# Kernel optimization log

Measured on AMD Instinct MI355X. Metric: run time of the kernel, lower is better.

The kernel has to match this reference:

```python
import math
import jax, jax.numpy as jnp
from jax import lax

D_MODEL = 1024
BATCH = 4
SEQ = 4096
DEPTH = 2

CHUNK = 64
EPS = 1e-6
D_MIX = D_MODEL
CONV_K = 4

SSD_HEADS = 8
SSD_HEAD_DIM = 64
SSD_DIM = SSD_HEADS * SSD_HEAD_DIM
SSD_GROUPS = 2
SSD_STATE = 128
SSD_CONV_DIM = SSD_DIM + 2 * SSD_GROUPS * SSD_STATE

ATT_HEADS = 4
ATT_KV_HEADS = 2
ATT_HEAD_DIM = 64
ATT_DIM = ATT_HEADS * ATT_HEAD_DIM
ATT_KV_DIM = ATT_KV_HEADS * ATT_HEAD_DIM
WINDOW = 128
WIN_CHUNKS = WINDOW // CHUNK

GDN_HEADS = 4
GDN_HEAD_K = 64
GDN_HEAD_V = 64
GDN_KDIM = GDN_HEADS * GDN_HEAD_K
GDN_DIM = GDN_HEADS * GDN_HEAD_V
GDN_CONV_DIM = 2 * GDN_KDIM + GDN_DIM

FF = ((8 * D_MODEL // 3 + 255) // 256) * 256

IN_SIZES = (ATT_DIM, ATT_KV_DIM, ATT_KV_DIM,
            SSD_DIM, SSD_CONV_DIM, SSD_HEADS,
            GDN_CONV_DIM, GDN_DIM, GDN_HEADS, GDN_HEADS)
IN_COLS = sum(IN_SIZES)


def _offsets(sizes):
    out, acc = [], 0
    for s in sizes[:-1]:
        acc += s
        out.append(acc)
    return out


def rmsnorm(x, w):
    xf = x.astype(jnp.float32)
    y = xf * lax.rsqrt(jnp.mean(xf * xf, axis=-1, keepdims=True) + EPS)
    return (y * w.astype(jnp.float32)).astype(x.dtype)


def l2norm(x):
    return x * lax.rsqrt(jnp.sum(x * x, axis=-1, keepdims=True) + EPS)


def causal_dwconv(x, w, b=None):
    k = w.shape[0]
    t = x.shape[1]
    xp = jnp.pad(x, ((0, 0), (k - 1, 0), (0, 0)))
    y = xp[:, 0:t] * w[0]
    for i in range(1, k):
        y = y + xp[:, i:i + t] * w[i]
    if b is not None:
        y = y + b
    return y


def alibi_slopes(n):
    return 2.0 ** (-8.0 * jnp.arange(1, n + 1, dtype=jnp.float32) / n)


def lower_exp_diff(cs):
    n = cs.shape[-1]
    tril = jnp.tril(jnp.ones((n, n), dtype=bool))
    diff = cs[..., :, None] - cs[..., None, :]
    return jnp.where(tril, jnp.exp(jnp.where(tril, diff, 0.0)), 0.0)


def swa_sink_alibi(q, k, v, sinks):
    bsz, t = q.shape[0], q.shape[1]
    nc = t // CHUNK
    grp = ATT_HEADS // ATT_KV_HEADS
    band = (WIN_CHUNKS + 1) * CHUNK
    qc = q.reshape(bsz, nc, CHUNK, ATT_KV_HEADS, grp, ATT_HEAD_DIM)
    padw = ((0, 0), (WIN_CHUNKS * CHUNK, 0), (0, 0))
    kp = jnp.pad(k, padw).reshape(bsz, nc + WIN_CHUNKS, CHUNK, ATT_KV_HEADS, ATT_HEAD_DIM)
    vp = jnp.pad(v, padw).reshape(bsz, nc + WIN_CHUNKS, CHUNK, ATT_KV_HEADS, ATT_HEAD_DIM)
    kb = jnp.concatenate([kp[:, j:j + nc] for j in range(WIN_CHUNKS + 1)], axis=2)
    vb = jnp.concatenate([vp[:, j:j + nc] for j in range(WIN_CHUNKS + 1)], axis=2)
    s = jnp.einsum('bcikgd,bcjkd->bckgij', qc, kb).astype(jnp.float32) * (ATT_HEAD_DIM ** -0.5)
    qi = jnp.arange(CHUNK)[:, None]
    kj = jnp.arange(band)[None, :]
    dist = jnp.abs(qi + WIN_CHUNKS * CHUNK - kj).astype(jnp.float32)
    slopes = alibi_slopes(ATT_HEADS).reshape(ATT_KV_HEADS, grp)
    s = s - slopes[:, :, None, None] * dist
    key_chunk = jnp.arange(nc)[:, None] - WIN_CHUNKS + (jnp.arange(band) // CHUNK)[None, :]
    valid = key_chunk >= 0
    s = jnp.where(valid[None, :, None, None, None, :], s, -jnp.inf)
    sink = jnp.broadcast_to(sinks.astype(jnp.float32).reshape(1, 1, ATT_KV_HEADS, grp, 1, 1),
                            s.shape[:-1] + (1,))
    p = jax.nn.softmax(jnp.concatenate([s, sink], axis=-1), axis=-1)[..., :band]
    o = jnp.einsum('bckgij,bcjkd->bcikgd', p.astype(v.dtype), vb)
    return o.reshape(bsz, t, ATT_DIM)


def ssd_mixer(z, xbc, dt, conv_w, conv_b, dt_bias, a_log, d_skip, norm_w):
    bsz, t = xbc.shape[0], xbc.shape[1]
    nc = t // CHUNK
    hpg = SSD_HEADS // SSD_GROUPS
    xbc = jax.nn.silu(causal_dwconv(xbc, conv_w, conv_b)).astype(jnp.float32)
    xs, bm, cm = jnp.split(xbc, [SSD_DIM, SSD_DIM + SSD_GROUPS * SSD_STATE], axis=-1)
    xs = xs.reshape(bsz, t, SSD_HEADS, SSD_HEAD_DIM)
    bm = jnp.repeat(bm.reshape(bsz, t, SSD_GROUPS, SSD_STATE), hpg, axis=2)
    cm = jnp.repeat(cm.reshape(bsz, t, SSD_GROUPS, SSD_STATE), hpg, axis=2)
    dt = jax.nn.softplus(dt.astype(jnp.float32) + dt_bias.astype(jnp.float32))
    a = -jnp.exp(a_log.astype(jnp.float32))
    xc = (xs * dt[..., None]).reshape(bsz, nc, CHUNK, SSD_HEADS, SSD_HEAD_DIM)
    bc = bm.reshape(bsz, nc, CHUNK, SSD_HEADS, SSD_STATE)
    cc = cm.reshape(bsz, nc, CHUNK, SSD_HEADS, SSD_STATE)
    da = (dt * a).reshape(bsz, nc, CHUNK, SSD_HEADS).transpose(0, 3, 1, 2)
    a_cs = jnp.cumsum(da, axis=-1)
    lmat = lower_exp_diff(a_cs)
    scores = jnp.einsum('bclhn,bcshn->bhcls', cc, bc) * lmat
    y_diag = jnp.einsum('bhcls,bcshp->bclhp', scores, xc)
    decay_states = jnp.exp(a_cs[..., -1:] - a_cs)
    chunk_states = jnp.einsum('bclhn,bhcl,bclhp->bchpn', bc, decay_states, xc)
    chunk_decay = jnp.exp(a_cs[..., -1])

    def step(state, inp):
        new, dec = inp
        return state * dec[..., None, None] + new, state

    init = jnp.zeros((bsz, SSD_HEADS, SSD_HEAD_DIM, SSD_STATE), jnp.float32)
    _, prev = lax.scan(step, init, (chunk_states.transpose(1, 0, 2, 3, 4),
                                    chunk_decay.transpose(2, 0, 1)))
    prev = prev.transpose(1, 0, 2, 3, 4)
    y_off = jnp.einsum('bclhn,bchpn,bhcl->bclhp', cc, prev, jnp.exp(a_cs))
    y = (y_diag + y_off).reshape(bsz, t, SSD_HEADS, SSD_HEAD_DIM) + xs * d_skip.astype(jnp.float32)[:, None]
    g = y.reshape(bsz, t, SSD_DIM) * jax.nn.silu(z.astype(jnp.float32))
    g = g.reshape(bsz, t, SSD_GROUPS, SSD_DIM // SSD_GROUPS)
    g = g * lax.rsqrt(jnp.mean(g * g, axis=-1, keepdims=True) + EPS)
    return (g.reshape(bsz, t, SSD_DIM) * norm_w.astype(jnp.float32)).astype(z.dtype)


def gdn_mixer(qkv, z, b, a, conv_w, dt_bias, a_log, norm_w):
    bsz, t = qkv.shape[0], qkv.shape[1]
    nc = t // CHUNK
    qkv = jax.nn.silu(causal_dwconv(qkv, conv_w)).astype(jnp.float32)
    q, k, v = jnp.split(qkv, [GDN_KDIM, 2 * GDN_KDIM], axis=-1)
    q = l2norm(q.reshape(bsz, t, GDN_HEADS, GDN_HEAD_K)) * (GDN_HEAD_K ** -0.5)
    k = l2norm(k.reshape(bsz, t, GDN_HEADS, GDN_HEAD_K))
    v = v.reshape(bsz, t, GDN_HEADS, GDN_HEAD_V)
    beta = jax.nn.sigmoid(b.astype(jnp.float32))
    g = -jnp.exp(a_log.astype(jnp.float32)) * jax.nn.softplus(a.astype(jnp.float32) + dt_bias.astype(jnp.float32))

    def chunks(u):
        return u.reshape(bsz, nc, CHUNK, GDN_HEADS, u.shape[-1]).transpose(0, 3, 1, 2, 4)

    qc, kc, vc = chunks(q), chunks(k), chunks(v)
    betac = beta.reshape(bsz, nc, CHUNK, GDN_HEADS).transpose(0, 3, 1, 2)
    gc = jnp.cumsum(g.reshape(bsz, nc, CHUNK, GDN_HEADS).transpose(0, 3, 1, 2), axis=-1)
    decay = lower_exp_diff(gc)
    kbeta = kc * betac[..., None]
    strict = jnp.tril(jnp.einsum('bhcid,bhcjd->bhcij', kbeta, kc) * decay, -1)
    rhs = jnp.concatenate([vc * betac[..., None], kbeta * jnp.exp(gc)[..., None]], axis=-1)
    sol = lax.linalg.triangular_solve(strict, rhs, left_side=True, lower=True, unit_diagonal=True)
    u, w = jnp.split(sol, [GDN_HEAD_V], axis=-1)
    qk = jnp.einsum('bhcid,bhcjd->bhcij', qc, kc) * decay

    def step(state, inp):
        q_i, k_i, u_i, w_i, qk_i, g_i = inp
        v_new = u_i - jnp.einsum('bhld,bhde->bhle', w_i, state)
        o = (jnp.einsum('bhld,bhde->bhle', q_i * jnp.exp(g_i)[..., None], state)
             + jnp.einsum('bhls,bhse->bhle', qk_i, v_new))
        g_last = g_i[..., -1]
        state = (state * jnp.exp(g_last)[..., None, None]
                 + jnp.einsum('bhld,bhle->bhde', k_i * jnp.exp(g_last[..., None] - g_i)[..., None], v_new))
        return state, o

    xs = tuple(jnp.moveaxis(u_, 2, 0) for u_ in (qc, kc, u, w, qk, gc))
    init = jnp.zeros((bsz, GDN_HEADS, GDN_HEAD_K, GDN_HEAD_V), jnp.float32)
    _, o = lax.scan(step, init, xs)
    o = o.transpose(1, 0, 3, 2, 4).reshape(bsz, t, GDN_HEADS, GDN_HEAD_V)
    o = o * lax.rsqrt(jnp.mean(o * o, axis=-1, keepdims=True) + EPS) * norm_w.astype(jnp.float32)
    o = o * jax.nn.silu(z.astype(jnp.float32).reshape(bsz, t, GDN_HEADS, GDN_HEAD_V))
    return o.reshape(bsz, t, GDN_DIM).astype(z.dtype)


def setup_inputs(seed: int = 0) -> dict:
    key = jax.random.key(seed)
    ks = jax.random.split(key, 24)
    L = DEPTH

    def nrm(k, shape, scale):
        return jax.random.normal(k, shape, jnp.float32) * scale

    def gain(k, shape):
        return 1.0 + 0.05 * jax.random.normal(k, shape, jnp.float32)

    def dt_bias_init(k, shape):
        u = jax.random.uniform(k, shape, jnp.float32, math.log(1e-3), math.log(1e-1))
        dtv = jnp.exp(u)
        return dtv + jnp.log(-jnp.expm1(-dtv))

    def a_log_init(k, shape):
        return jnp.log(jax.random.uniform(k, shape, jnp.float32, 1.0, 16.0))

    return {
        "x": nrm(ks[0], (BATCH, SEQ, D_MODEL), 1.0),
        "pre_mix_norm": gain(ks[1], (L, D_MODEL)),
        "post_mix_norm": gain(ks[2], (L, D_MODEL)),
        "pre_ffn_norm": gain(ks[3], (L, D_MODEL)),
        "post_ffn_norm": gain(ks[4], (L, D_MODEL)),
        "w_in": nrm(ks[5], (L, D_MODEL, IN_COLS), D_MODEL ** -0.5),
        "w_out": nrm(ks[6], (L, D_MIX, D_MODEL), D_MIX ** -0.5),
        "attn_sinks": nrm(ks[7], (L, ATT_HEADS), 0.5),
        "ssd_conv_w": nrm(ks[8], (L, CONV_K, SSD_CONV_DIM), CONV_K ** -0.5),
        "ssd_conv_b": nrm(ks[9], (L, SSD_CONV_DIM), 0.01),
        "ssd_dt_bias": dt_bias_init(ks[10], (L, SSD_HEADS)),
        "ssd_A_log": a_log_init(ks[11], (L, SSD_HEADS)),
        "ssd_D": 1.0 + 0.1 * jax.random.normal(ks[12], (L, SSD_HEADS), jnp.float32),
        "ssd_norm_w": gain(ks[13], (L, SSD_DIM)),
        "gdn_conv_w": nrm(ks[14], (L, CONV_K, GDN_CONV_DIM), CONV_K ** -0.5),
        "gdn_dt_bias": dt_bias_init(ks[15], (L, GDN_HEADS)),
        "gdn_A_log": a_log_init(ks[16], (L, GDN_HEADS)),
        "gdn_norm_w": gain(ks[17], (L, GDN_HEAD_V)),
        "ffn_w_gate": nrm(ks[18], (L, D_MODEL, FF), D_MODEL ** -0.5),
        "ffn_w_up": nrm(ks[19], (L, D_MODEL, FF), D_MODEL ** -0.5),
        "ffn_w_down": nrm(ks[20], (L, FF, D_MODEL), FF ** -0.5),
    }


def reference(x, pre_mix_norm, post_mix_norm, pre_ffn_norm, post_ffn_norm, w_in, w_out,
              attn_sinks, ssd_conv_w, ssd_conv_b, ssd_dt_bias, ssd_A_log, ssd_D, ssd_norm_w,
              gdn_conv_w, gdn_dt_bias, gdn_A_log, gdn_norm_w, ffn_w_gate, ffn_w_up, ffn_w_down):
    offs = _offsets(IN_SIZES)
# ... rest of the reference not shown
```

## Files before the change

### kernel.hip

```cpp
#include <hip/hip_runtime.h>
#include <hip/hip_cooperative_groups.h>
#include <cstdio>
#include <cstdint>
namespace cg = cooperative_groups;
namespace pg8 {
#define PG8_LAS __attribute__((address_space(3)))
typedef unsigned short bf16_t;
typedef short bf16x8 __attribute__((ext_vector_type(8)));
typedef float f32x4 __attribute__((ext_vector_type(4)));
typedef unsigned u32x4 __attribute__((ext_vector_type(4)));
constexpr int BM = 256, BK = 64, HALF = 128, HTB = HALF * BK * 2  , STAGE_BYTES = 8 * HTB, NXCD = 8, WGM = 8;

__host__ __device__ __forceinline__ int lds_byte(int r, int c) { const int st = (r >> 4) * 2 + (c >> 5), rr = r & 15, cc = c & 31, ob = rr * 64 + cc * 2; return st * 1024 + (ob ^ (((ob >> 9) & 1) << 5)); }
__host__ __device__ __forceinline__ void stage_rc(int b, int& R, int& C) { const int st = b / 1024, sb = b % 1024, swz = sb ^ (((sb >> 9) & 1) << 5); R = (st >> 1) * 16 + swz / 64; C = (st & 1) * 32 + (swz % 64) / 2; }
__host__ __device__ __forceinline__ int perm32(int rho) { const int n = rho >> 4, i = rho & 15; return 8 * (i >> 2) + 4 * n + (i & 3); }

struct Unit { int pm, pn; };
struct Gemm { const bf16_t* A; const bf16_t* Bt; int M, N, K; };

struct StaticOrder {
    int nM, nN, nwg, G, c;
    __host__ __device__ void init(int M, int N, int G_, int c_) { nM = M / BM; nN = N / BM; nwg = nM * nN; G = G_; c = c_; }
    __host__ __device__ bool next(int i, Unit& u) const {
        const long L = (long)i * G + c; if (L >= nwg) return false;
// ... 138 lines not shown
            PG8_BAR; PG8_WAIT_L(0); PG8_MMA(0, 1, At, B1); PG8_BAR;
            PG8_LDA(At, 1, 1); PG8_STAGE(PG8_SA(1, 0), a3, voffA);
            PG8_BAR; PG8_WAIT_L(0); PG8_MMA(1, 0, At, B0); PG8_BAR; PG8_SCHED;
            PG8_STAGE(PG8_SB(1, 1), b3 + hstep, voffB);
            PG8_WAIT_V(6); PG8_BAR; PG8_MMA(1, 1, At, B1); PG8_BAR;
            }
        }
        if constexpr (ALIGN_EPI) { if (wr == 0) PG8_BAR; }
        if constexpr (!Epi::AFTER_DRAIN) { E(acc, cur, wr, wc, fr, fq); S.done(cur); }
        if (!has_next) break;
#pragma unroll
        for (int a = 0; a < 2; ++a)
#pragma unroll
            for (int b = 0; b < 2; ++b)
#pragma unroll
                for (int m = 0; m < 4; ++m)
#pragma unroll
                    for (int n = 0; n < 2; ++n) acc[a][b][m][n] = (f32x4){0.f, 0.f, 0.f, 0.f};
        cur = nxt; cA = nA; cB = nB; ++ui;
        if constexpr (ALIGN_EPI) { if (wr == 1) PG8_BAR; }
    }
    PG8_WAIT_V(0);
    if constexpr (!ALIGN_EPI) { if (wr == 0) PG8_BAR; }
    PG8_BAR;
    if constexpr (Epi::AFTER_DRAIN) { E.fused(acc, cur, wr, wc, fr, fq, lds, wid, lane); S.done(cur); }
#undef PG8_SA
#undef PG8_SB
#undef PG8_STAGE
#undef PG8_LDA
#undef PG8_LDB
#undef PG8_MMA
#undef PG8_WAIT_V
#undef PG8_WAIT_L
#undef PG8_BAR
#undef PG8_SCHED
}
}
constexpr int BATCH = 4, SEQ = 4096, DM = 1024, NCH = 64, CH = 64, MTOK = BATCH * SEQ, DEPTH = 2;
constexpr int NPROJ = 3072, IN_COLS = 3088, FF = 2816;
constexpr float EPS = 1e-6f;
constexpr size_t MiB = 1u << 20;
constexpr size_t WS_SMALL = 1 * MiB, WS_ACS = 2 * MiB, WS_CDEC = 2 * MiB + 512 * 1024, WS_EGL = 2 * MiB + 768 * 1024;
constexpr size_t WS_WIN = 3 * MiB, WS_WOUT = 9 * MiB, WS_WGU = 11 * MiB, WS_WDN = 22 * MiB;
constexpr size_t WS_XN = 28 * MiB;
constexpr size_t WS_GU = 28 * MiB, WS_GW = 36 * MiB, WS_GQE = 44 * MiB, WS_GQK = 52 * MiB, WS_GKDT = 244 * MiB;
constexpr size_t WS_PROJ = 60 * MiB, WS_H = 60 * MiB;
constexpr size_t WS_MIX = 156 * MiB;
constexpr size_t WS_STATES = 188 * MiB, WS_YPART = 220 * MiB, WS_CCONV = 236 * MiB, WS_TMP = 188 * MiB;
constexpr size_t WS_END = 252 * MiB;
constexpr int LDS_BYTES = 147456;
#ifndef REP_C
#define REP_C 1
#endif
#ifndef REP_ATT
#define REP_ATT 1
#endif
#ifndef RG_CONV
#define RG_CONV 1
#endif
#ifndef RG_KK
#define RG_KK 1
#endif
#ifndef RG_SOLVE
#define RG_SOLVE 1
#endif
#ifndef REP_C1
#define REP_C1 1
#endif
#ifndef REP_C2
#define REP_C2 1
#endif
#ifndef REP_D
#define REP_D 1
#endif
#ifndef REP_E
#define REP_E 1
#endif

#define LAS __attribute__((address_space(3)))
#define DEV __device__ __forceinline__
typedef unsigned short bf16;
typedef short bf16x8 __attribute__((ext_vector_type(8)));
typedef float f32x4 __attribute__((ext_vector_type(4)));
typedef unsigned u32x4 __attribute__((ext_vector_type(4)));
typedef unsigned u32x2 __attribute__((ext_vector_type(2)));

DEV unsigned f2bf(float f) { unsigned u = __builtin_bit_cast(unsigned, f); return (u + 0x7fffu + ((u >> 16) & 1u)) >> 16; }
DEV unsigned pk2(float lo, float hi) { return f2bf(lo) | (f2bf(hi) << 16); }
DEV float bf2f(unsigned b) { return __builtin_bit_cast(float, b << 16); }
DEV float bflo(unsigned w) { return __builtin_bit_cast(float, w << 16); }
DEV float bfhi(unsigned w) { return __builtin_bit_cast(float, w & 0xffff0000u); }
DEV float silu(float x) { return x * __builtin_amdgcn_rcpf(1.0f + __expf(-x)); }
DEV float softplus(float x) { return fmaxf(x, 0.f) + log1pf(expf(-fabsf(x))); }
template <int CTRL> DEV float dpp_f(float v) { return __builtin_bit_cast(float, __builtin_amdgcn_update_dpp(0, __builtin_bit_cast(int, v), CTRL, 0xF, 0xF, true)); }
DEV float red4_sum(float v) { v += dpp_f<0xB1>(v); v += dpp_f<0x4E>(v); return v; }
DEV float red8_sum(float v) { v = red4_sum(v); v += dpp_f<0x141>(v); return v; }
DEV float red16_sum(float v) { v = red8_sum(v); v += dpp_f<0x140>(v); return v; }
DEV float red16_max(float v) { v = fmaxf(v, dpp_f<0xB1>(v)); v = fmaxf(v, dpp_f<0x4E>(v)); v = fmaxf(v, dpp_f<0x141>(v)); v = fmaxf(v, dpp_f<0x140>(v)); return v; }
DEV float rdlane(float v, int l) { return __builtin_bit_cast(float, __builtin_amdgcn_readlane(__builtin_bit_cast(int, v), l)); }
DEV float wave_sum(float v) { v = red16_sum(v); return (rdlane(v, 0) + rdlane(v, 16)) + (rdlane(v, 32) + rdlane(v, 48)); }
DEV float wave_incl_scan(float v, int lane) {
    v += dpp_f<0x111>(v); v += dpp_f<0x112>(v); v += dpp_f<0x114>(v); v += dpp_f<0x118>(v);
    const float t0 = rdlane(v, 15), t1 = rdlane(v, 31), t2 = rdlane(v, 47);
    const int r = lane >> 4;
    return v + (r > 0 ? t0 : 0.f) + (r > 1 ? t1 : 0.f) + (r > 2 ? t2 : 0.f);
}
DEV float frcp(float x) { return __builtin_amdgcn_rcpf(x); }
DEV f32x4 mma_tile(const LAS bf16* A, int lda, const LAS bf16* B, int ldb, int K, int lane, f32x4 acc) {
    const LAS bf16* ap = A + (lane & 15) * lda + (lane >> 4) * 8;
    const LAS bf16* bp = B + (lane & 15) * ldb + (lane >> 4) * 8;
    for (int k = 0; k < K; k += 32) {
        const bf16x8 a = *(const LAS bf16x8*)(ap + k), b = *(const LAS bf16x8*)(bp + k);
        acc = __builtin_amdgcn_mfma_f32_16x16x32_bf16(a, b, acc, 0, 0, 0);
    }
    return acc;
}

struct Params {
    const float *x, *pre_mix, *post_mix, *pre_ffn, *post_ffn, *w_in, *w_out, *sinks, *sconv_w, *sconv_b, *sdt_bias, *sA_log, *sD, *snorm_w,
                *gconv_w, *gdt_bias, *gA_log, *gnorm_w, *w_gate, *w_up, *w_down;
    float* out; unsigned char* ws;
};

DEV void tr_item(const float* W, int ldw, int col0, bf16* WT, int K, int drow0, int rs, LAS float* scr, int kb, int nb, int lane) {
    const int k0 = 64 * kb, n0 = 32 * nb;
#pragma unroll 8
    for (int i = 0; i < 32; ++i) { const int kk = 2 * i + (lane >> 5); scr[kk * 33 + (lane & 31)] = W[(size_t)(k0 + kk) * ldw + col0 + n0 + (lane & 31)]; }
    asm volatile("s_waitcnt lgkmcnt(0)" ::: "memory");
    const int c = lane & 7;
#pragma unroll
    for (int j = 0; j < 4; ++j) { const int n = (lane >> 3) + 8 * j; const LAS float* s = scr + (8 * c) * 33 + n;
        u32x4 o; o.x = pk2(s[0 * 33], s[1 * 33]); o.y = pk2(s[2 * 33], s[3 * 33]); o.z = pk2(s[4 * 33], s[5 * 33]); o.w = pk2(s[6 * 33], s[7 * 33]);
        *(u32x4*)(WT + (size_t)(drow0 + (n0 + n) * rs) * K + k0 + 8 * c) = o; }
    asm volatile("s_waitcnt lgkmcnt(0)" ::: "memory");
}
DEV void convert_weights(const Params& p, int l, LAS unsigned char* lds, int gw, int NGW, int wave, int lane) {
    LAS float* scr = (LAS float*)(lds + wave * 8448);
    const float* win = p.w_in + (size_t)l * DM * IN_COLS; const float* wout = p.w_out + (size_t)l * DM * DM;
    const float* wg = p.w_gate + (size_t)l * DM * FF; const float* wu = p.w_up + (size_t)l * DM * FF; const float* wd = p.w_down + (size_t)l * FF * DM;
    bf16* WIN = (bf16*)(p.ws + WS_WIN); bf16* WOUT = (bf16*)(p.ws + WS_WOUT); bf16* WGU = (bf16*)(p.ws + WS_WGU); bf16* WDN = (bf16*)(p.ws + WS_WDN);
    constexpr int I_IN = 16 * 96, I_OUT = 16 * 32, I_G = 16 * 88, I_D = 44 * 32;
// ... 232 lines not shown
                    acc = __builtin_amdgcn_mfma_f32_16x16x32_bf16(bfr, xf[k], acc, 0, 0, 0); }
                u32x2 o; o.x = pk2(acc[0], acc[1]); o.y = pk2(acc[2], acc[3]);
                *(u32x2*)(STATES + ((((size_t)b * NCH + c) * 8 + hh) * 64 + pt * 16 + (lane & 15)) * 128 + nt * 16 + (lane >> 4) * 4) = o; } }
    }
    __syncthreads();
}
DEV void ssd_scan_all(const Params& p, int bx, LAS unsigned char* lds, int tid) {
    asm volatile("" : "+v"(tid));
    bf16* STATES = (bf16*)(p.ws + WS_STATES); const float* CDEC = (const float*)(p.ws + WS_CDEC);
    LAS float* decS = (LAS float*)lds;
    const int idx = bx * 512 + tid, b = idx >> 15, rem = idx & 32767, hh = rem >> 12, pn2 = rem & 4095;
    if (tid < 64) decS[tid] = CDEC[((size_t)b * NCH + tid) * 8 + hh];
    unsigned* base = (unsigned*)(STATES + ((size_t)b * NCH * 8 + hh) * 8192) + pn2;
    unsigned nw[NCH];
#pragma unroll
    for (int c = 0; c < NCH; ++c) nw[c] = base[(size_t)c * 8 * 4096];
    __syncthreads();
    float s0 = 0.f, s1 = 0.f;
#pragma unroll
    for (int c = 0; c < NCH; ++c) { const float d = decS[c];
        base[(size_t)c * 8 * 4096] = pk2(s0, s1);
        s0 = s0 * d + bflo(nw[c]); s1 = s1 * d + bfhi(nw[c]); }
    __syncthreads();
}
DEV void ssd_p3_unit(const Params& p, int l, int u, LAS unsigned char* lds, int tid) {
    asm volatile("" : "+v"(tid));
    const int b = u >> 7, c = (u >> 1) & 63, g = u & 1, wave = tid >> 6, lane = tid & 63;
    const bf16* PROJ = (const bf16*)(p.ws + WS_PROJ); const float* ACS = (const float*)(p.ws + WS_ACS);
    const bf16* STATES = (const bf16*)(p.ws + WS_STATES); const bf16* YPART = (const bf16*)(p.ws + WS_YPART); const bf16* CCONV = (const bf16*)(p.ws + WS_CCONV);
    bf16* MIX = (bf16*)(p.ws + WS_MIX);
    LAS bf16* Cm = (LAS bf16*)lds;
    LAS bf16* Prev = Cm + 64 * 136;
    LAS float* Gb = (LAS float*)Prev;
    LAS float* acsS = (LAS float*)(Prev + 4 * 64 * 136);
    const size_t t0 = (size_t)b * SEQ + (size_t)c * CH;
    const int h = wave >> 1, hh = g * 4 + h;
    u32x4 rc[2], rp[8]; u32x2 ry[8], rz[8]; float racs = 0.f;
#pragma unroll
    for (int k = 0; k < 2; ++k) { const int idx = tid + k * 512, r = idx >> 4, v = idx & 15; rc[k] = *(const u32x4*)(CCONV + (t0 + r) * 256 + g * 128 + v * 8); }
#pragma unroll
    for (int k = 0; k < 8; ++k) { const int idx = tid + k * 512, hq = idx >> 10, r = (idx >> 4) & 63, v = idx & 15;
        rp[k] = *(const u32x4*)(STATES + ((((size_t)b * NCH + c) * 8 + g * 4 + hq) * 64 + r) * 128 + v * 8); }
    if (tid < 256) racs = ACS[(t0 + (tid & 63)) * 8 + g * 4 + (tid >> 6)];
#pragma unroll
    for (int ti = 0; ti < 8; ++ti) { const int tt = (wave & 1) * 8 + ti, mt = tt >> 2, nt = tt & 3, lr = mt * 16 + (lane & 15), p0 = nt * 16 + (lane >> 4) * 4;
        ry[ti] = *(const u32x2*)(YPART + (t0 + lr) * 512 + hh * 64 + p0); rz[ti] = *(const u32x2*)(PROJ + (t0 + lr) * NPROJ + 512 + hh * 64 + p0); }
#pragma unroll
    for (int k = 0; k < 2; ++k) { const int idx = tid + k * 512, r = idx >> 4, v = idx & 15; *(LAS u32x4*)(Cm + r * 136 + v * 8) = rc[k]; }
#pragma unroll
    for (int k = 0; k < 8; ++k) { const int idx = tid + k * 512, hq = idx >> 10, r = (idx >> 4) & 63, v = idx & 15; *(LAS u32x4*)(Prev + hq * 64 * 136 + r * 136 + v * 8) = rp[k]; }
    if (tid < 256) acsS[tid] = racs;
    __syncthreads();
    f32x4 acc[8];
#pragma unroll
    for (int ti = 0; ti < 8; ++ti) { const int tt = (wave & 1) * 8 + ti, mt = tt >> 2, nt = tt & 3;
        acc[ti] = mma_tile(Prev + h * 64 * 136 + nt * 16 * 136, 136, Cm + mt * 16 * 136, 136, 128, lane, (f32x4){0.f, 0.f, 0.f, 0.f}); }
    __syncthreads();
#pragma unroll
    for (int ti = 0; ti < 8; ++ti) { const int tt = (wave & 1) * 8 + ti, mt = tt >> 2, nt = tt & 3, lr = mt * 16 + (lane & 15), p0 = nt * 16 + (lane >> 4) * 4;
        const float ea = __expf(acsS[h * 64 + lr]);
        f32x4 gv;
        gv.x = (bflo(ry[ti].x) + ea * acc[ti][0]) * silu(bflo(rz[ti].x)); gv.y = (bfhi(ry[ti].x) + ea * acc[ti][1]) * silu(bfhi(rz[ti].x));
        gv.z = (bflo(ry[ti].y) + ea * acc[ti][2]) * silu(bflo(rz[ti].y)); gv.w = (bfhi(ry[ti].y) + ea * acc[ti][3]) * silu(bfhi(rz[ti].y));
        *(LAS f32x4*)(Gb + lr * 260 + h * 64 + p0) = gv; }
    __syncthreads();
    {
        const int lr = tid >> 3, part = tid & 7;
        const f32x4* nwp = (const f32x4*)(p.snorm_w + (size_t)l * 512 + g * 256 + part * 32);
        f32x4 nw[8], v[8]; float ss = 0.f;
#pragma unroll
        for (int k = 0; k < 8; ++k) nw[k] = nwp[k];
#pragma unroll
        for (int k = 0; k < 8; ++k) { v[k] = *(const LAS f32x4*)(Gb + lr * 260 + part * 32 + k * 4); ss += (v[k].x * v[k].x + v[k].y * v[k].y) + (v[k].z * v[k].z + v[k].w * v[k].w); }
        ss = red8_sum(ss);
        const float rstd = rsqrtf(ss * (1.0f / 256.0f) + EPS);
        bf16* dst = MIX + (t0 + lr) * DM + 256 + g * 256 + part * 32;
#pragma unroll
        for (int k = 0; k < 4; ++k) { const f32x4 a = v[2 * k] * rstd * nw[2 * k], bq = v[2 * k + 1] * rstd * nw[2 * k + 1];
            u32x4 o; o.x = pk2(a.x, a.y); o.y = pk2(a.z, a.w); o.z = pk2(bq.x, bq.y); o.w = pk2(bq.z, bq.w);
            *(u32x4*)(dst + 8 * k) = o; }
    }
    __syncthreads();
}

DEV void gdn_pre_unit(const Params& p, int l, int u, LAS unsigned char* lds, int tid) {
    asm volatile("" : "+v"(tid));
    const int b = u >> 8, c = (u >> 2) & 63, hg = u & 3, wave = tid >> 6, lane = tid & 63;
    const int ub = (b * 4 + hg) * 64 + c;
    const bf16* PROJ = (const bf16*)(p.ws + WS_PROJ); const float* SMALL = (const float*)(p.ws + WS_SMALL);
    bf16* GU = (bf16*)(p.ws + WS_GU) + (size_t)ub * 4096; bf16* GW = (bf16*)(p.ws + WS_GW) + (size_t)ub * 4096; bf16* GQE = (bf16*)(p.ws + WS_GQE) + (size_t)ub * 4096;
    bf16* GQK = (bf16*)(p.ws + WS_GQK) + (size_t)ub * 4096; bf16* GKDT = (bf16*)(p.ws + WS_GKDT) + (size_t)ub * 4096; float* EGL = (float*)(p.ws + WS_EGL);
    LAS bf16* Raw = (LAS bf16*)lds;
    LAS float* Xn = (LAS float*)lds;
    LAS float* Qs = (LAS float*)(lds + 25728);
    LAS float* Ks = Qs + 64 * 65;
    LAS float* Vs = Ks + 64 * 65;
    LAS float* Am = Vs + 64 * 65;
    LAS float* betaS = Am + 64 * 64;
    LAS float* gcS = betaS + 64;
    LAS float* scwS = gcS + 64;
    LAS float* egS = scwS + 64;
    LAS float* kdS = egS + 64;
    LAS float* R = kdS + 64;
    LAS float* At = R + 64 * 128;
    LAS float* Dv = At + 64 * 64;
    const size_t t0 = (size_t)b * SEQ + (size_t)c * CH;
    u32x4 rr[4];
#pragma unroll
    for (int k = 0; k < 4; ++k) { const int idx = tid + k * 512, row = idx / 24, rem = idx % 24, seg = rem >> 3, v = rem & 7;
// ... 57 lines not shown
        const int bb = lane >> 4, cc = lane & 15;
        float x[16];
#pragma unroll
        for (int i = 0; i < 16; ++i) {
            float acc = (i == cc) ? 1.f : 0.f;
#pragma unroll
            for (int q4 = 0; q4 < 4; ++q4) if (q4 * 4 < i) { const f32x4 a = *(const LAS f32x4*)(Am + (bb * 16 + i) * 64 + bb * 16 + q4 * 4);
                if (q4 * 4 + 0 < i) acc -= a.x * x[q4 * 4 + 0];
                if (q4 * 4 + 1 < i) acc -= a.y * x[q4 * 4 + 1];
                if (q4 * 4 + 2 < i) acc -= a.z * x[q4 * 4 + 2];
                if (q4 * 4 + 3 < i) acc -= a.w * x[q4 * 4 + 3]; }
            x[i] = acc;
            Dv[bb * 256 + i * 16 + cc] = acc;
        }
    } else {
#pragma unroll 4
        for (int e = tid; e < 8192; e += 448) { const int i = e >> 7, col = e & 127;
            R[e] = (col < 64) ? Vs[i * 65 + col] * betaS[i] : Ks[i * 65 + col - 64] * scwS[i]; }
#pragma unroll 4
        for (int e = tid; e < 4096; e += 448) { const int r = e >> 6, d = e & 63;
            GQE[e] = (bf16)f2bf(Qs[r * 65 + d] * egS[r]);
            GKDT[e] = (bf16)f2bf(Ks[d * 65 + r] * kdS[d]); }
    }
    __syncthreads();
    {
        const int col = tid & 127, q = tid >> 7;
        bf16* dstg = (col >= 64 ? GW : GU) + (col & 63);
#pragma unroll 1
        for (int rb = 0; rb < 4; ++rb) {
            if (rb > 0) {
                LAS float* rp = R + (16 * rb + 4 * q) * 128 + col;
                float r0 = rp[0], r1 = rp[128], r2 = rp[256], r3 = rp[384];
                const LAS float* xp = Xn + col; const LAS float* ap = At + 16 * rb + 4 * q;
#pragma unroll 8
                for (int j = 0; j < 16 * rb; ++j) { const float xj = xp[j * 128]; const f32x4 a = *(const LAS f32x4*)(ap + j * 64);
                    r0 -= a.x * xj; r1 -= a.y * xj; r2 -= a.z * xj; r3 -= a.w * xj; }
                rp[0] = r0; rp[128] = r1; rp[256] = r2; rp[384] = r3;
                __syncthreads();
            }
            float rv[16];
#pragma unroll
            for (int jj = 0; jj < 16; ++jj) rv[jj] = R[(16 * rb + jj) * 128 + col];
#pragma unroll
            for (int k = 0; k < 4; ++k) { const int ii = 4 * q + k; const LAS f32x4* dp = (const LAS f32x4*)(Dv + rb * 256 + ii * 16);
                const f32x4 d0 = dp[0], d1 = dp[1], d2 = dp[2], d3 = dp[3];
                const float acc = ((d0.x * rv[0] + d0.y * rv[1]) + (d0.z * rv[2] + d0.w * rv[3])) + ((d1.x * rv[4] + d1.y * rv[5]) + (d1.z * rv[6] + d1.w * rv[7]))
                                + ((d2.x * rv[8] + d2.y * rv[9]) + (d2.z * rv[10] + d2.w * rv[11])) + ((d3.x * rv[12] + d3.y * rv[13]) + (d3.z * rv[14] + d3.w * rv[15]));
                Xn[(16 * rb + ii) * 128 + col] = acc; dstg[(16 * rb + ii) * 64] = (bf16)f2bf(acc); }
            __syncthreads();
        }
    }
    }
}
DEV void gdn_scan_block(const Params& p, int bh, LAS unsigned char* lds, int tid) {
    asm volatile("" : "+v"(tid));
    const int b = bh >> 2, hg = bh & 3, wave = tid >> 6, lane = tid & 63;
    const size_t ub0 = (size_t)bh * 64;
    const bf16* GM0 = (const bf16*)(p.ws + WS_GW) + ub0 * 4096; const bf16* GM1 = (const bf16*)(p.ws + WS_GQE) + ub0 * 4096;
    const bf16* GM2 = (const bf16*)(p.ws + WS_GQK) + ub0 * 4096; const bf16* GM3 = (const bf16*)(p.ws + WS_GKDT) + ub0 * 4096;
    const bf16* GM4 = (const bf16*)(p.ws + WS_GU) + ub0 * 4096;
    const float* EGL = (const float*)(p.ws + WS_EGL) + ub0;
    bf16* MIX = (bf16*)(p.ws + WS_MIX);
    LAS bf16* OPS = (LAS bf16*)lds;
    LAS bf16* PRV = OPS + 2 * 5 * 4608;
    LAS float* egS = (LAS float*)(PRV + 4 * 2 * 1152);
    if (tid < 64) egS[tid] = EGL[tid];
    if (wave < 4) {
        const int es = wave, fr = lane & 15, fq = lane >> 4;
        LAS bf16* Stp = PRV + es * 2304; LAS bf16* Vtp = Stp + 1152;
        for (int i = lane; i < 1152; i += 64) Stp[i] = 0;
        f32x4 Sacc[4];
#pragma unroll
        for (int mt = 0; mt < 4; ++mt) Sacc[mt] = (f32x4){0.f, 0.f, 0.f, 0.f};
        bf16* obase = MIX + ((size_t)b * SEQ + fr) * DM + 768 + hg * 64 + es * 16 + fq * 4;
        __syncthreads();
#pragma unroll 2
        for (int c = 0; c < NCH; ++c) {
            const LAS bf16* Wb = OPS + (c & 1) * 5 * 4608;
            const int fo = fr * 72 + fq * 8;
            const bf16x8 fS0 = *(const LAS bf16x8*)(Stp + fo), fS1 = *(const LAS bf16x8*)(Stp + fo + 32);
            bf16x8 fW[4][2], fQE[4][2], fQK[4][2], fKD[4][2]; u32x2 uw[4];
#pragma unroll
            for (int mt = 0; mt < 4; ++mt)
#pragma unroll
                for (int ks = 0; ks < 2; ++ks) fW[mt][ks] = *(const LAS bf16x8*)(Wb + mt * 16 * 72 + fo + ks * 32);
#pragma unroll
            for (int mt = 0; mt < 4; ++mt) uw[mt] = *(const LAS u32x2*)(Wb + 4 * 4608 + (mt * 16 + fr) * 72 + es * 16 + fq * 4);
#pragma unroll
            for (int mt = 0; mt < 4; ++mt)
#pragma unroll
                for (int ks = 0; ks < 2; ++ks) fQE[mt][ks] = *(const LAS bf16x8*)(Wb + 4608 + mt * 16 * 72 + fo + ks * 32);
#pragma unroll
            for (int mt = 0; mt < 4; ++mt)
#pragma unroll
                for (int ks = 0; ks < 2; ++ks) fKD[mt][ks] = *(const LAS bf16x8*)(Wb + 3 * 4608 + mt * 16 * 72 + fo + ks * 32);
#pragma unroll
            for (int mt = 0; mt < 4; ++mt)
#pragma unroll
                for (int ks = 0; ks < 2; ++ks) fQK[mt][ks] = *(const LAS bf16x8*)(Wb + 2 * 4608 + mt * 16 * 72 + fo + ks * 32);
            const float egl = egS[c];
            f32x4 av[4], ov[4];
#pragma unroll
            for (int mt = 0; mt < 4; ++mt) {
                av[mt] = __builtin_amdgcn_mfma_f32_16x16x32_bf16(fS0, fW[mt][0], (f32x4){0.f, 0.f, 0.f, 0.f}, 0, 0, 0);
                av[mt] = __builtin_amdgcn_mfma_f32_16x16x32_bf16(fS1, fW[mt][1], av[mt], 0, 0, 0); }
#pragma unroll
            for (int mt = 0; mt < 4; ++mt) {
                ov[mt] = __builtin_amdgcn_mfma_f32_16x16x32_bf16(fS0, fQE[mt][0], (f32x4){0.f, 0.f, 0.f, 0.f}, 0, 0, 0);
                ov[mt] = __builtin_amdgcn_mfma_f32_16x16x32_bf16(fS1, fQE[mt][1], ov[mt], 0, 0, 0); }
#pragma unroll
            for (int mt = 0; mt < 4; ++mt) {
                LAS bf16* vp = Vtp + (fq * 4) * 72 + mt * 16 + fr;
                vp[0] = (bf16)f2bf(bflo(uw[mt].x) - av[mt][0]); vp[72] = (bf16)f2bf(bfhi(uw[mt].x) - av[mt][1]);
                vp[144] = (bf16)f2bf(bflo(uw[mt].y) - av[mt][2]); vp[216] = (bf16)f2bf(bfhi(uw[mt].y) - av[mt][3]); }
            const bf16x8 fV0 = *(const LAS bf16x8*)(Vtp + fo), fV1 = *(const LAS bf16x8*)(Vtp + fo + 32);
#pragma unroll
            for (int mt = 0; mt < 4; ++mt) {
                f32x4 sa = Sacc[mt] * egl;
                sa = __builtin_amdgcn_mfma_f32_16x16x32_bf16(fKD[mt][0], fV0, sa, 0, 0, 0);
                sa = __builtin_amdgcn_mfma_f32_16x16x32_bf16(fKD[mt][1], fV1, sa, 0, 0, 0);
                Sacc[mt] = sa;
                u32x2 sw; sw.x = pk2(sa[0], sa[1]); sw.y = pk2(sa[2], sa[3]);
// ... 96 lines not shown
        const unsigned gen = old / nloc;
        if (old + 1u == (gen + 1u) * nloc) {
            __builtin_amdgcn_fence(__ATOMIC_RELEASE, "agent");
            asm volatile("s_waitcnt vmcnt(0)" ::: "memory");
            const unsigned og = xb_add(&bar[XB_TOP], 1u);
            const unsigned tg = og / nx;
            if (og + 1u == (tg + 1u) * nx) xb_add(&bar[XB_TOPGEN], 1u);
            else XB_SPIN(xb_ld(&bar[XB_TOPGEN]) == tg, bar);
            __builtin_amdgcn_fence(__ATOMIC_ACQUIRE, "agent");
            xb_add(&bar[XB_XGEN(b.x)], 1u);
            asm volatile("s_waitcnt vmcnt(0)" ::: "memory");
        } else {
            XB_SPIN(xb_ld(&bar[XB_XGEN(b.x)]) == gen, bar);
            __builtin_amdgcn_fence(__ATOMIC_ACQUIRE, "agent");
            asm volatile("s_waitcnt vmcnt(0)" ::: "memory");
        }
    }
    __syncthreads();
}
__global__ void __launch_bounds__(512, 2) fwd_megakernel(Params p) {
    extern __shared__ __attribute__((aligned(16))) unsigned char lds_raw[];
    cg::grid_group grid = cg::this_grid();
    LAS unsigned char* lds = (LAS unsigned char*)lds_raw;
    const int tid = threadIdx.x, lane = tid & 63, wave = __builtin_amdgcn_readfirstlane(tid >> 6);
    const int G = gridDim.x, bx = blockIdx.x, gw = bx * 8 + wave, NGW = G * 8;
    bf16* XN = (bf16*)(p.ws + WS_XN); float* SMALL = (float*)(p.ws + WS_SMALL); bf16* TMP = (bf16*)(p.ws + WS_TMP);
    bf16* PROJ = (bf16*)(p.ws + WS_PROJ); bf16* MIX = (bf16*)(p.ws + WS_MIX); bf16* HB = (bf16*)(p.ws + WS_H);
    LAS float* wsT = (LAS float*)(lds + 69632);
    volatile LAS unsigned* misc = (volatile LAS unsigned*)(lds + 147200);
    if (tid < 4) misc[tid] = 0u;
    __syncthreads();
    XcdBarrier xbar = xcd_barrier_post((unsigned*)p.ws, misc);
#define GSYNC() xcd_barrier(xbar)

#define PHASE_IDS() int tidp = threadIdx.x; int lq = l; asm volatile("" : "+v"(tidp), "+s"(lq)); const int lanep = tidp & 63; const int wavep = __builtin_amdgcn_readfirstlane(tidp >> 6); const int gwp = bx * 8 + wavep; (void)lanep; (void)gwp; (void)lq
#pragma unroll 1
    for (int l = 0; l < DEPTH; ++l) {
        {
            PHASE_IDS();
            convert_weights(p, lq, lds, gwp, NGW, wavep, lanep);
            if (lq == 0) {
                stage_small(p, 0, wsT, tidp);
                __syncthreads();
                rowpass<0>(p.x, nullptr, nullptr, p.pre_mix, nullptr, XN, SMALL, wsT, gwp, NGW, lanep);
            }
        }
        if (l == 0) grid.sync(); else GSYNC();
#ifdef REP_SYNC
        for (int rep = 0; rep < REP_SYNC; ++rep) GSYNC();
#endif
        {
            pg8::Gemm g{XN, (const bf16*)(p.ws + WS_WIN), MTOK, NPROJ, DM}; pg8::StaticOrder S; S.init(MTOK, NPROJ, G, bx);
            pg8::EpiStoreBf16 E{PROJ, NPROJ};
            pg8::gemm_phase<pg8::EpiStoreBf16, pg8::StaticOrder, true, true>(lds, g, S, E);
        }
        GSYNC();
        {
            PHASE_IDS();
            for (int u = bx; u < 1024; u += G) gdn_pre_unit(p, lq, u, lds, tidp);
        }
        GSYNC();
        {
            PHASE_IDS();
            if (bx < 16) gdn_scan_block(p, bx, lds, tidp);
            else { for (int u = bx - 16; u < 1024; u += G - 16) { if (u < 512) ssd_p1_unit(p, lq, u, lds, tidp); else attn_unit(p, lq, u - 512, lds, tidp); } }
        }
        GSYNC();
        {
            PHASE_IDS();
            for (int vb = bx; vb < 256; vb += G) ssd_scan_all(p, vb, lds, tidp);
        }
        GSYNC();
        {
            PHASE_IDS();
            for (int rep = 0; rep < REP_E; ++rep) {
                if (rep) GSYNC();
                for (int u = bx; u < 512; u += G) ssd_p3_unit(p, lq, u, lds, tidp);
            }
            gdn_post(p, lq, gwp, NGW, lanep);
        }
        GSYNC();
        {
            pg8::Gemm g{MIX, (const bf16*)(p.ws + WS_WOUT), MTOK, DM, DM}; pg8::StaticOrder S; S.init(MTOK, DM, G, bx);
            pg8::EpiStoreBf16 E{TMP, DM};
            pg8::gemm_phase<pg8::EpiStoreBf16, pg8::StaticOrder, true, true>(lds, g, S, E);
        }
        GSYNC();
        {
            PHASE_IDS();
            rowpass<1>(lq == 0 ? p.x : p.out, TMP, p.post_mix + (size_t)lq * DM, p.pre_ffn + (size_t)lq * DM, p.out, XN, nullptr, wsT, gwp, NGW, lanep);
        }
        GSYNC();
        {
            pg8::Gemm g{XN, (const bf16*)(p.ws + WS_WGU), MTOK, 2 * FF, DM}; pg8::StaticOrder S; S.init(MTOK, 2 * FF, G, bx);
            pg8::EpiSwiGLU E{HB, FF};
            pg8::gemm_phase<pg8::EpiSwiGLU, pg8::StaticOrder, true, true>(lds, g, S, E);
        }
        GSYNC();
        {
            pg8::Gemm g{HB, (const bf16*)(p.ws + WS_WDN), MTOK, DM, FF}; pg8::StaticOrder S; S.init(MTOK, DM, G, bx);
            pg8::EpiStoreBf16 E{TMP, DM};
            pg8::gemm_phase<pg8::EpiStoreBf16, pg8::StaticOrder, true, true>(lds, g, S, E);
        }
        GSYNC();
        {
            PHASE_IDS();
            if (lq + 1 < DEPTH) {
                stage_small(p, lq + 1, wsT, tidp);
                __syncthreads();
                rowpass<2>(p.out, TMP, p.post_ffn + (size_t)lq * DM, p.pre_mix + (size_t)(lq + 1) * DM, p.out, XN, SMALL, wsT, gwp, NGW, lanep);
                __syncthreads();
            } else {
                rowpass<3>(p.out, TMP, p.post_ffn + (size_t)lq * DM, nullptr, p.out, nullptr, nullptr, wsT, gwp, NGW, lanep);
            }
        }
    }
}

extern "C" void kernel_launch(void* const* d_in, const int* in_sizes, int n_in, void* d_out, int out_size, void* d_ws, size_t ws_size, hipStream_t stream) {
    static int grid = 0;
    if (grid == 0) {
        if (n_in != 21 || out_size != MTOK * DM || ws_size < WS_END) { fprintf(stderr, "kernel_launch: unexpected shapes (n_in %d out %d ws %zu)\n", n_in, out_size, ws_size); grid = -1; return; }
        int dev = 0, cus = 0, per_cu = 0;
        hipGetDevice(&dev); hipDeviceGetAttribute(&cus, hipDeviceAttributeMultiprocessorCount, dev);
        if (hipFuncSetAttribute((const void*)fwd_megakernel, hipFuncAttributeMaxDynamicSharedMemorySize, LDS_BYTES) != hipSuccess) { fprintf(stderr, "kernel_launch: hipFuncSetAttribute failed\n"); grid = -1; return; }
        hipOccupancyMaxActiveBlocksPerMultiprocessor(&per_cu, (const void*)fwd_megakernel, 512, LDS_BYTES);
        if (per_cu < 1) { fprintf(stderr, "kernel_launch: occupancy query says %d blocks per CU\n", per_cu); per_cu = 1; }
        (void)hipGetLastError();
        grid = cus;
    }
    if (grid < 0) return;
    if (hipMemsetAsync(d_ws, 0, 16384, stream) != hipSuccess) { fprintf(stderr, "kernel_launch: memset of the barrier words failed\n"); return; }
    Params p{};
    const float** pp = (const float**)&p;
    for (int i = 0; i < 21; ++i) pp[i] = (const float*)d_in[i];
    p.out = (float*)d_out; p.ws = (unsigned char*)d_ws;
    void* args[] = {&p};
    hipError_t e = hipLaunchCooperativeKernel((const void*)fwd_megakernel, dim3(grid), dim3(512), args, LDS_BYTES, stream);
    if (e != hipSuccess) fprintf(stderr, "cooperative launch failed: %s (grid %d)\n", hipGetErrorString(e), grid);
}
```

Before: 1.450 ms.

## Split GDN scan across twice the blocks and use hardware bf16 packing

```diff
diff --git a/kernel.hip b/kernel.hip
--- a/kernel.hip
+++ b/kernel.hip
@@ -214,6 +214,18 @@
 #ifndef REP_C
 #define REP_C 1
 #endif
+#ifndef REP_P1
+#define REP_P1 1
+#endif
+#ifndef REP_DS
+#define REP_DS 1
+#endif
+#ifndef RP3_MMA
+#define RP3_MMA 1
+#endif
+#ifndef REP_GEMM
+#define REP_GEMM 1
+#endif
 #ifndef REP_ATT
 #define REP_ATT 1
 #endif
@@ -247,8 +259,10 @@
 typedef unsigned u32x4 __attribute__((ext_vector_type(4)));
 typedef unsigned u32x2 __attribute__((ext_vector_type(2)));
 
-DEV unsigned f2bf(float f) { unsigned u = __builtin_bit_cast(unsigned, f); return (u + 0x7fffu + ((u >> 16) & 1u)) >> 16; }
-DEV unsigned pk2(float lo, float hi) { return f2bf(lo) | (f2bf(hi) << 16); }
+typedef float f32x2_t __attribute__((ext_vector_type(2)));
+typedef __bf16 bf16x2_t __attribute__((ext_vector_type(2)));
+DEV unsigned pk2(float lo, float hi) { const f32x2_t v = {lo, hi}; const bf16x2_t b = __builtin_convertvector(v, bf16x2_t); return __builtin_bit_cast(unsigned, b); }
+DEV unsigned f2bf(float f) { return pk2(f, 0.f) & 0xffffu; }
 DEV float bf2f(unsigned b) { return __builtin_bit_cast(float, b << 16); }
 DEV float bflo(unsigned w) { return __builtin_bit_cast(float, w << 16); }
 DEV float bfhi(unsigned w) { return __builtin_bit_cast(float, w & 0xffff0000u); }
@@ -587,9 +601,11 @@
     if (tid < 256) acsS[tid] = racs;
     __syncthreads();
     f32x4 acc[8];
+    for (int rq_ = 0; rq_ < RP3_MMA; ++rq_) {
 #pragma unroll
     for (int ti = 0; ti < 8; ++ti) { const int tt = (wave & 1) * 8 + ti, mt = tt >> 2, nt = tt & 3;
         acc[ti] = mma_tile(Prev + h * 64 * 136 + nt * 16 * 136, 136, Cm + mt * 16 * 136, 136, 128, lane, (f32x4){0.f, 0.f, 0.f, 0.f}); }
+    asm volatile("" ::: "memory"); }
     __syncthreads();
 #pragma unroll
     for (int ti = 0; ti < 8; ++ti) { const int tt = (wave & 1) * 8 + ti, mt = tt >> 2, nt = tt & 3, lr = mt * 16 + (lane & 15), p0 = nt * 16 + (lane >> 4) * 4;
@@ -753,8 +769,9 @@
     }
     }
 }
-DEV void gdn_scan_block(const Params& p, int bh, LAS unsigned char* lds, int tid) {
+DEV void gdn_scan_block(const Params& p, int bh2, LAS unsigned char* lds, int tid) {
     asm volatile("" : "+v"(tid));
+    const int bh = bh2 >> 1, half = bh2 & 1;
     const int b = bh >> 2, hg = bh & 3, wave = tid >> 6, lane = tid & 63;
     const size_t ub0 = (size_t)bh * 64;
     const bf16* GM0 = (const bf16*)(p.ws + WS_GW) + ub0 * 4096; const bf16* GM1 = (const bf16*)(p.ws + WS_GQE) + ub0 * 4096;
@@ -766,9 +783,12 @@
     LAS bf16* PRV = OPS + 2 * 5 * 4608;
     LAS float* egS = (LAS float*)(PRV + 4 * 2 * 1152);
     if (tid < 64) egS[tid] = EGL[tid];
-    if (wave < 4) {
-        const int es = wave, fr = lane & 15, fq = lane >> 4;
-        LAS bf16* Stp = PRV + es * 2304; LAS bf16* Vtp = Stp + 1152;
+    if (wave >= 2 && wave < 4) {
+        __syncthreads();
+        for (int c = 0; c < NCH; ++c) __syncthreads();
+    } else if (wave < 2) {
+        const int es = half * 2 + wave, fr = lane & 15, fq = lane >> 4;
+        LAS bf16* Stp = PRV + wave * 2304; LAS bf16* Vtp = Stp + 1152;
         for (int i = lane; i < 1152; i += 64) Stp[i] = 0;
         f32x4 Sacc[4];
 #pragma unroll
@@ -971,18 +991,19 @@
         {
             pg8::Gemm g{XN, (const bf16*)(p.ws + WS_WIN), MTOK, NPROJ, DM}; pg8::StaticOrder S; S.init(MTOK, NPROJ, G, bx);
             pg8::EpiStoreBf16 E{PROJ, NPROJ};
-            pg8::gemm_phase<pg8::EpiStoreBf16, pg8::StaticOrder, true, true>(lds, g, S, E);
+            for (int rg_ = 0; rg_ < REP_GEMM; ++rg_) { if (rg_) GSYNC(); pg8::gemm_phase<pg8::EpiStoreBf16, pg8::StaticOrder, true, true>(lds, g, S, E); }
         }
         GSYNC();
         {
             PHASE_IDS();
-            for (int u = bx; u < 1024; u += G) gdn_pre_unit(p, lq, u, lds, tidp);
+            for (int rep = 0; rep < REP_C; ++rep) { if (rep) GSYNC(); for (int u = bx; u < 1024; u += G) gdn_pre_unit(p, lq, u, lds, tidp); }
         }
         GSYNC();
         {
             PHASE_IDS();
-            if (bx < 16) gdn_scan_block(p, bx, lds, tidp);
-            else { for (int u = bx - 16; u < 1024; u += G - 16) { if (u < 512) ssd_p1_unit(p, lq, u, lds, tidp); else attn_unit(p, lq, u - 512, lds, tidp); } }
+            for (int rep = 0; rep < REP_D; ++rep) { if (rep) GSYNC();
+            if (bx < 32) { for (int r2 = 0; r2 < REP_DS; ++r2) gdn_scan_block(p, bx, lds, tidp); }
+            else { for (int u = bx - 32; u < 1024; u += G - 32) { if (u < 512) { for (int r2 = 0; r2 < REP_P1; ++r2) ssd_p1_unit(p, lq, u, lds, tidp); } else { for (int r2 = 0; r2 < REP_ATT; ++r2) attn_unit(p, lq, u - 512, lds, tidp); } } } }
         }
         GSYNC();
         {
@@ -1002,7 +1023,7 @@
         {
             pg8::Gemm g{MIX, (const bf16*)(p.ws + WS_WOUT), MTOK, DM, DM}; pg8::StaticOrder S; S.init(MTOK, DM, G, bx);
             pg8::EpiStoreBf16 E{TMP, DM};
-            pg8::gemm_phase<pg8::EpiStoreBf16, pg8::StaticOrder, true, true>(lds, g, S, E);
+            for (int rg_ = 0; rg_ < REP_GEMM; ++rg_) { if (rg_) GSYNC(); pg8::gemm_phase<pg8::EpiStoreBf16, pg8::StaticOrder, true, true>(lds, g, S, E); }
         }
         GSYNC();
         {
@@ -1013,13 +1034,13 @@
         {
             pg8::Gemm g{XN, (const bf16*)(p.ws + WS_WGU), MTOK, 2 * FF, DM}; pg8::StaticOrder S; S.init(MTOK, 2 * FF, G, bx);
             pg8::EpiSwiGLU E{HB, FF};
-            pg8::gemm_phase<pg8::EpiSwiGLU, pg8::StaticOrder, true, true>(lds, g, S, E);
+            for (int rg_ = 0; rg_ < REP_GEMM; ++rg_) { if (rg_) GSYNC(); pg8::gemm_phase<pg8::EpiSwiGLU, pg8::StaticOrder, true, true>(lds, g, S, E); }
         }
         GSYNC();
         {
             pg8::Gemm g{HB, (const bf16*)(p.ws + WS_WDN), MTOK, DM, FF}; pg8::StaticOrder S; S.init(MTOK, DM, G, bx);
             pg8::EpiStoreBf16 E{TMP, DM};
-            pg8::gemm_phase<pg8::EpiStoreBf16, pg8::StaticOrder, true, true>(lds, g, S, E);
+            for (int rg_ = 0; rg_ < REP_GEMM; ++rg_) { if (rg_) GSYNC(); pg8::gemm_phase<pg8::EpiStoreBf16, pg8::StaticOrder, true, true>(lds, g, S, E); }
         }
         GSYNC();
         {
```

After: 1.405 ms. 1.03x faster.
